# Optimization experiments

Measured on AMD Instinct MI355X. Metric: run time of the kernel, lower is better.

Reference implementation:

```python
import math
import jax
import jax.numpy as jnp
from jax import lax

D_MODEL = 1024
BATCH = 8
SEQ = 2048
DEPTH = 2

GRID_W = 64
CTX_LEN = 256
N_MIXERS = 2
N_MLA = (DEPTH + 1) // 2
N_HYENA = DEPTH // 2

MLA_HEADS = 16
QK_NOPE = 64
QK_ROPE = 32
QK_DIM = QK_NOPE + QK_ROPE
V_HEAD = 64
Q_LORA = 512
KV_LORA = 256
ROPE_THETA = 10000.0
Q_BLOCK = 128

HY_BANDS = 16
HY_POS_DIM = 1 + 2 * HY_BANDS
HY_FILTER_HIDDEN = 64
HY_DECAY_SLOW = math.log(100.0) / 1.5
HY_DECAY_FAST = math.log(100.0) / 0.3
HY_FILTER_INIT = 0.02

D_FF = 2816

EPS = 1e-6
F32 = jnp.float32


def rmsnorm(x, g):
    xf = x.astype(F32)
    y = xf * lax.rsqrt(jnp.mean(xf * xf, axis=-1, keepdims=True) + EPS)
    return (y * g.astype(F32)).astype(x.dtype)


def modulate(h, shift, scale):
    return h * (1 + scale) + shift


def dwconv3(x, w, b):
    xp = jnp.pad(x, ((0, 0), (1, 1), (0, 0)))
    return xp[:, :-2] * w[0] + xp[:, 1:-1] * w[1] + xp[:, 2:] * w[2] + b


def axial_rope_tables(rows):
    row = jnp.repeat(jnp.arange(rows, dtype=F32), GRID_W)
    col = jnp.tile(jnp.arange(GRID_W, dtype=F32), rows)
    half = QK_ROPE // 2
    inv_freq = ROPE_THETA ** (-jnp.arange(0, half, 2, dtype=F32) / half)
    ang_r = row[:, None] * inv_freq
    ang_c = col[:, None] * inv_freq
    ang = jnp.concatenate([ang_r, ang_r, ang_c, ang_c], axis=-1)
    return jnp.cos(ang), jnp.sin(ang)


def apply_axial_rope(x, cos, sin):
    q = QK_ROPE // 4
    xf = x.astype(F32)
    rot = jnp.concatenate([-xf[..., q:2 * q], xf[..., :q], -xf[..., 3 * q:], xf[..., 2 * q:3 * q]], axis=-1)
    return (xf * cos + rot * sin).astype(x.dtype)


def mla_queries(h, w_dq, g_q, w_uq, cos, sin):
    B, L, _ = h.shape
    cq = rmsnorm(h @ w_dq, g_q)
    q = (cq @ w_uq).reshape(B, L, MLA_HEADS, QK_DIM)
    q_nope, q_pe = q[..., :QK_NOPE], q[..., QK_NOPE:]
    if cos is not None:
        q_pe = apply_axial_rope(q_pe, cos[None, :, None, :], sin[None, :, None, :])
    return jnp.concatenate([q_nope, q_pe], axis=-1)


def mla_keys_values(h, w_dkv, g_kv, w_uk, w_uv, cos, sin):
    B, L, _ = h.shape
    kv = h @ w_dkv
    ckv = rmsnorm(kv[..., :KV_LORA], g_kv)
    k_pe = kv[..., KV_LORA:]
    if cos is not None:
        k_pe = apply_axial_rope(k_pe, cos[None], sin[None])
    k_nope = (ckv @ w_uk).reshape(B, L, MLA_HEADS, QK_NOPE)
    v = (ckv @ w_uv).reshape(B, L, MLA_HEADS, V_HEAD)
    k_pe = jnp.broadcast_to(k_pe[:, :, None, :], (B, L, MLA_HEADS, QK_ROPE))
    return jnp.concatenate([k_nope, k_pe], axis=-1), v


def block_attention(q, k, v):
    B, Lq, H, dk = q.shape
    nblk = Lq // Q_BLOCK
    scale = 1.0 / math.sqrt(dk)
    qb = q.reshape(B, nblk, Q_BLOCK, H, dk).transpose(1, 0, 2, 3, 4)

    def one_block(qblk):
        s = jnp.einsum('bqhd,bkhd->bhqk', qblk, k).astype(F32) * scale
        p = jax.nn.softmax(s, axis=-1).astype(v.dtype)
        return jnp.einsum('bhqk,bkhd->bqhd', p, v)

    o = lax.map(one_block, qb)
    return o.transpose(1, 0, 2, 3, 4).reshape(B, Lq, H * v.shape[-1])


def hyena_pos_features(L):
    t = jnp.linspace(0.0, 1.0, L, dtype=F32)
    w = 2.0 * math.pi * jnp.arange(L, dtype=F32) / L
    f = jnp.linspace(1e-4, HY_BANDS - 1, HY_BANDS, dtype=F32)
    z = jnp.concatenate([t[:, None], jnp.cos(w[:, None] * f), -jnp.sin(w[:, None] * f)], axis=-1)
    return t, z


def hyena_filters(L, f_w1, f_b1, f_freq1, f_w2, f_b2, f_freq2, f_w3, decay):
    t, z = hyena_pos_features(L)
    h = jnp.sin(f_freq1.astype(F32) * (z @ f_w1.astype(F32) + f_b1.astype(F32)))
    h = jnp.sin(f_freq2.astype(F32) * (h @ f_w2.astype(F32) + f_b2.astype(F32)))
    h = h @ f_w3.astype(F32)
    window = jnp.exp(-t[:, None] * jnp.abs(decay.astype(F32))[None, :])
    d = h.shape[1] // 2
    return h[:, :d] * window, h[:, d:] * window


def two_sided_fftconv(u, h_fwd, h_bwd):
    L = u.shape[1]
    filt = jnp.concatenate([h_fwd, jnp.zeros((1, h_fwd.shape[1]), F32), h_bwd[1:][::-1]], axis=0)
    filt_f = jnp.fft.rfft(filt, n=2 * L, axis=0)
    u_f = jnp.fft.rfft(u.astype(F32), n=2 * L, axis=1)
    y = jnp.fft.irfft(u_f * filt_f[None], n=2 * L, axis=1)[:, :L]
    return y.astype(u.dtype)


def hyena_mixer(u, w_in, b_in, conv_w, conv_b, f_w1, f_b1, f_freq1, f_w2, f_b2, f_freq2, f_w3, decay, d_bias, w_out, b_out):
    L = u.shape[1]
    z = dwconv3(u @ w_in + b_in, conv_w, conv_b)
    x1, x2, v = jnp.split(z, 3, axis=-1)
    h_fwd, h_bwd = hyena_filters(L, f_w1, f_b1, f_freq1, f_w2, f_b2, f_freq2, f_w3, decay)
    v = v * x2
    y = (two_sided_fftconv(v, h_fwd, h_bwd) + v * d_bias) * x1
    return y @ w_out + b_out


def conv_ffn(h, w_up, conv_w, conv_b, w_down):
    z = dwconv3(h @ w_up, conv_w, conv_b)
    a, g = jnp.split(z, 2, axis=-1)
    return (jax.nn.silu(g) * a) @ w_down


def setup_inputs(seed: int = 0) -> dict:
    key = jax.random.key(seed)
    ks = jax.random.split(key, 40)
    D = D_MODEL

    def nrm(i, shape, scale):
        return jax.random.normal(ks[i], shape, F32) * scale

    def gain(i, shape):
        return 1.0 + nrm(i, shape, 0.05)

    decay_base = jnp.linspace(HY_DECAY_SLOW, HY_DECAY_FAST, D, dtype=F32)
    return {
        'x': nrm(0, (BATCH, SEQ, D), 1.0),
        'c': nrm(1, (BATCH, D), 1.0),
        'ctx': nrm(2, (BATCH, CTX_LEN, D), 1.0),
        'c_ctx': nrm(3, (D,), 1.0),
        'mod_w': nrm(4, (DEPTH, D, 6 * D), D ** -0.5),
        'mod_b': nrm(5, (DEPTH, 6 * D), 0.02),
        'norm_mix_g': gain(6, (DEPTH, D)),
        'norm_ffn_g': gain(7, (DEPTH, D)),
        'mla_w_dq': nrm(8, (N_MLA, D, Q_LORA), D ** -0.5),
        'mla_g_q': gain(9, (N_MLA, Q_LORA)),
        'mla_w_uq': nrm(10, (N_MLA, Q_LORA, MLA_HEADS * QK_DIM), Q_LORA ** -0.5),
        'mla_w_dkv': nrm(11, (N_MLA, D, KV_LORA + QK_ROPE), D ** -0.5),
        'mla_g_kv': gain(12, (N_MLA, KV_LORA)),
        'mla_w_uk': nrm(13, (N_MLA, KV_LORA, MLA_HEADS * QK_NOPE), KV_LORA ** -0.5),
        'mla_w_uv': nrm(14, (N_MLA, KV_LORA, MLA_HEADS * V_HEAD), KV_LORA ** -0.5),
        'mla_w_o': nrm(15, (N_MLA, MLA_HEADS * V_HEAD, D), (MLA_HEADS * V_HEAD) ** -0.5),
        'hy_w_in': nrm(16, (N_HYENA, D, 3 * D), D ** -0.5),
        'hy_b_in': nrm(17, (N_HYENA, 3 * D), 0.02),
        'hy_conv_w': nrm(18, (N_HYENA, 3, 3 * D), 3 ** -0.5),
        'hy_conv_b': nrm(19, (N_HYENA, 3 * D), 0.02),
        'hy_f_w1': nrm(20, (N_HYENA, HY_POS_DIM, HY_FILTER_HIDDEN), HY_POS_DIM ** -0.5),
        'hy_f_b1': nrm(21, (N_HYENA, HY_FILTER_HIDDEN), 0.1),
        'hy_f_freq1': gain(22, (N_HYENA, HY_FILTER_HIDDEN)),
        'hy_f_w2': nrm(23, (N_HYENA, HY_FILTER_HIDDEN, HY_FILTER_HIDDEN), HY_FILTER_HIDDEN ** -0.5),
        'hy_f_b2': nrm(24, (N_HYENA, HY_FILTER_HIDDEN), 0.1),
        'hy_f_freq2': gain(25, (N_HYENA, HY_FILTER_HIDDEN)),
        'hy_f_w3': nrm(26, (N_HYENA, HY_FILTER_HIDDEN, 2 * D), HY_FILTER_INIT),
        'hy_decay': decay_base[None, :] * (1.0 + nrm(27, (N_HYENA, D), 0.05)),
        'hy_d_bias': nrm(28, (N_HYENA, D), 1.0),
        'hy_w_out': nrm(29, (N_HYENA, D, D), D ** -0.5),
        'hy_b_out': nrm(30, (N_HYENA, D), 0.02),
        'ffn_w_up': nrm(31, (DEPTH, D, 2 * D_FF), D ** -0.5),
        'ffn_conv_w': nrm(32, (DEPTH, 3, 2 * D_FF), 3 ** -0.5),
        'ffn_conv_b': nrm(33, (DEPTH, 2 * D_FF), 0.02),
        'ffn_w_down': nrm(34, (DEPTH, D_FF, D), D_FF ** -0.5),
        'final_g': gain(35, (D,)),
    }


def reference(x, c, ctx, c_ctx, mod_w, mod_b, norm_mix_g, norm_ffn_g,
              mla_w_dq, mla_g_q, mla_w_uq, mla_w_dkv, mla_g_kv, mla_w_uk, mla_w_uv, mla_w_o,
              hy_w_in, hy_b_in, hy_conv_w, hy_conv_b, hy_f_w1, hy_f_b1, hy_f_freq1, hy_f_w2, hy_f_b2,
              hy_f_freq2, hy_f_w3, hy_decay, hy_d_bias, hy_w_out, hy_b_out,
              ffn_w_up, ffn_conv_w, ffn_conv_b, ffn_w_down, final_g):
    L = x.shape[1]
    ROWS = L // GRID_W
    cos, sin = axial_rope_tables(ROWS)
    silu_c = jax.nn.silu(c)
    silu_cc = jax.nn.silu(c_ctx)
    h_ctx = ctx
    for i in range(DEPTH):
        last = i == DEPTH - 1
        j = i // N_MIXERS
        mod_x = silu_c @ mod_w[i] + mod_b[i]
        mod_c = silu_cc @ mod_w[i] + mod_b[i]
        sh1, sc1, g1, sh2, sc2, g2 = [m[:, None, :] for m in jnp.split(mod_x, 6, axis=-1)]
        csh1, csc1, cg1, csh2, csc2, cg2 = jnp.split(mod_c, 6, axis=-1)
        hx = modulate(rmsnorm(x, norm_mix_g[i]), sh1, sc1)
        if i % N_MIXERS == 0:
            hc = modulate(rmsnorm(h_ctx, norm_mix_g[i]), csh1, csc1)
            qx = mla_queries(hx, mla_w_dq[j], mla_g_q[j], mla_w_uq[j], cos, sin)
            kx, vx = mla_keys_values(hx, mla_w_dkv[j], mla_g_kv[j], mla_w_uk[j], mla_w_uv[j], cos, sin)
            kc, vc = mla_keys_values(hc, mla_w_dkv[j], mla_g_kv[j], mla_w_uk[j], mla_w_uv[j], None, None)
            ox = block_attention(qx, jnp.concatenate([kc, kx], axis=1), jnp.concatenate([vc, vx], axis=1))
            x = x + g1 * (ox @ mla_w_o[j])
            if not last:
                qc = mla_queries(hc, mla_w_dq[j], mla_g_q[j], mla_w_uq[j], None, None)
                oc = block_attention(qc, kc, vc)
                h_ctx = h_ctx + cg1 * (oc @ mla_w_o[j])
        else:
            hy = (hy_w_in[j], hy_b_in[j], hy_conv_w[j], hy_conv_b[j], hy_f_w1[j], hy_f_b1[j], hy_f_freq1[j],
                  hy_f_w2[j], hy_f_b2[j], hy_f_freq2[j], hy_f_w3[j], hy_decay[j], hy_d_bias[j],
                  hy_w_out[j], hy_b_out[j])
            x = x + g1 * hyena_mixer(hx, *hy)
            if not last:
                hc = modulate(rmsnorm(h_ctx, norm_mix_g[i]), csh1, csc1)
                h_ctx = h_ctx + cg1 * hyena_mixer(hc, *hy)
        ffn = (ffn_w_up[i], ffn_conv_w[i], ffn_conv_b[i], ffn_w_down[i])
        x = x + g2 * conv_ffn(modulate(rmsnorm(x, norm_ffn_g[i]), sh2, sc2), *ffn)
        if not last:
            h_ctx = h_ctx + cg2 * conv_ffn(modulate(rmsnorm(h_ctx, norm_ffn_g[i]), csh2, csc2), *ffn)
    return rmsnorm(x, final_g)
```

## Files before the change

kernel.hip:

```cpp
#include <hip/hip_runtime.h>
#include <hip/hip_cooperative_groups.h>
#include <cstdio>
namespace cg = cooperative_groups;

typedef unsigned short bf16_t;
typedef short bf16x8 __attribute__((ext_vector_type(8)));
typedef float f32x4 __attribute__((ext_vector_type(4)));
typedef float f32x16 __attribute__((ext_vector_type(16)));

#define LDS_BYTES 163840
#define HALF_LDS 81920
#define NPHASE 19

struct P {
  const float *x, *c, *ctx, *c_ctx, *mod_w, *mod_b, *norm_mix_g, *norm_ffn_g;
  const float *w_dq, *g_q, *w_uq, *w_dkv, *g_kv, *w_uk, *w_uv, *w_o;
  const float *hy_w_in, *hy_b_in, *hy_conv_w, *hy_conv_b, *f_w1, *f_b1, *f_freq1, *f_w2, *f_b2, *f_freq2, *f_w3, *hy_decay, *hy_d_bias, *hy_w_out, *hy_b_out;
  const float *ffn_w_up, *ffn_conv_w, *ffn_conv_b, *ffn_w_down, *final_g;
  float* X;
  bf16_t *wt_dq, *wt_dkv, *wt_uq, *wt_uk, *wt_uv, *wt_o, *wt_hin, *wt_hout, *wt_up0, *wt_up1, *wt_dn0, *wt_dn1;
  float *modv, *rq, *rkv, *modp;
  unsigned* bar;
  bf16_t *wt_f3, *h2bf, *X16;
  bf16_t *Rf, *kpe, *hxc, *cq, *kv, *Q, *Kn, *Vt, *act, *x1h, *vvT, *Yp;
// ... 272 lines not shown
  const int lane = get_tid() & 63, wv = get_tid() >> 6;
  const float* g = p.norm_mix_g;
  for (int idx = get_bid() * 256 + get_tid(); idx < 110592; idx += VGRID * 256) {
    const int lr = idx / 6144; const int n = idx - lr * 6144; const int layer = lr / 9;
    p.modv[idx] = p.modp[idx] + p.modp[110592 + idx] + p.modp[2 * 110592 + idx] + p.modp[3 * 110592 + idx] + p.mod_b[layer * 6144 + n];
  }
  for (int r = (get_bid() * 4 + wv) * 2; r < 18432; r += VGRID * 8) {
    const int b = r / 2304, pp = r - b * 2304;
    const float* src; const float* mv;
    if (pp < 256) { src = p.ctx + ((size_t)b * 256 + pp) * 1024; mv = p.modp + (size_t)8 * 6144; }
    else { src = p.x + ((size_t)b * 2048 + pp - 256) * 1024; mv = p.modp + (size_t)b * 6144; }
    normmod_row2<true>(src, g, mv, mv + 1024, p.hxc + (size_t)r * 1024, lane, p.mod_b);
  }
}
__device__ __forceinline__ void phase_normmod_x(CP& p, const float* g, int layer, int chunk) {
  const int lane = get_tid() & 63, wv = get_tid() >> 6;
  for (int r = (get_bid() * 4 + wv) * 2; r < 16384; r += VGRID * 8) {
    const int b = r >> 11;
    const float* mv = p.modv + (size_t)(layer * 9 + b) * 6144 + chunk * 1024;
    normmod_row2<false, true>(p.X16 + (size_t)r * 1024, g, mv, mv + 1024, p.hxc + (size_t)r * 1024, lane);
  }
}
__device__ __forceinline__ void phase_final_norm(CP& p) {
  const int lane = get_tid() & 63, wv = get_tid() >> 6;
  for (int r = get_bid() * 4 + wv; r < 16384; r += VGRID * 4) {
    const bf16_t* srow = p.X16 + (size_t)r * 1024;
    float* row = p.X + (size_t)r * 1024;
    f32x4 v[4]; float ss = 0.f;
#pragma unroll
    for (int i = 0; i < 4; ++i) { v[i] = ld4_bf16(srow + lane * 4 + 256 * i); ss += v[i][0] * v[i][0] + v[i][1] * v[i][1] + v[i][2] * v[i][2] + v[i][3] * v[i][3]; }
    ss = wave_sum(ss);
    const float rr = rsqrtf(ss * (1.0f / 1024.0f) + 1e-6f);
#pragma unroll
    for (int i = 0; i < 4; ++i) {
      const int k = lane * 4 + 256 * i;
      const f32x4 g4 = *(const f32x4*)(p.final_g + k);
      f32x4 o; o[0] = v[i][0] * rr * g4[0]; o[1] = v[i][1] * rr * g4[1]; o[2] = v[i][2] * rr * g4[2]; o[3] = v[i][3] * rr * g4[3];
      *(f32x4*)(row + k) = o;
    }
  }
}

__device__ __forceinline__ void phase_rowstat(CP& p) {
  const int lane = get_tid() & 63, wv = get_tid() >> 6;
  for (int r = get_bid() * 4 + wv; r < 18432; r += VGRID * 4) {
    const int b = r / 2304, pp = r - b * 2304;
    const bf16_t* kvr = p.kv + (size_t)r * 288;
    {
      const uint2 u = *(const uint2*)(kvr + lane * 4);
      const float a0 = bf2f((bf16_t)(u.x & 0xffff)), a1 = bf2f((bf16_t)(u.x >> 16)), a2 = bf2f((bf16_t)(u.y & 0xffff)), a3 = bf2f((bf16_t)(u.y >> 16));
      float ss = a0 * a0 + a1 * a1 + a2 * a2 + a3 * a3;
      ss = wave_sum(ss);
      if (lane == 0) p.rkv[r] = rsqrtf(ss * (1.0f / 256.0f) + 1e-6f);
    }
    {
      const int i = lane & 31;
      const float xv = bf2f(kvr[256 + i]);
      const float ov = __shfl_xor(xv, 8);
      float res = xv;
      if (pp >= 256) {
        const int t = pp - 256;
        const int quarter = i >> 3, idx = i & 7;
        const float pos = (quarter < 2) ? (float)(t >> 6) : (float)(t & 63);
        const float inv = exp2f(-(float)idx * (13.287712379549449f / 8.0f));
        const float ang = pos * inv;
        const float cs = __cosf(ang), sn = __sinf(ang);
        res = xv * cs + ((quarter & 1) ? ov : -ov) * sn;
      }
      if (lane < 32) p.kpe[(size_t)r * 32 + i] = f2bf(res);
    }
    if (pp >= 256) {
      const int xr = b * 2048 + pp - 256;
      const uint4 u = *(const uint4*)(p.cq + (size_t)xr * 512 + lane * 8);
      const unsigned uu[4] = {u.x, u.y, u.z, u.w};
      float ss = 0.f;
#pragma unroll
      for (int j = 0; j < 4; ++j) { const float a = bf2f((bf16_t)(uu[j] & 0xffff)), bb = bf2f((bf16_t)(uu[j] >> 16)); ss += a * a + bb * bb; }
      ss = wave_sum(ss);
      if (lane == 0) p.rq[xr] = rsqrtf(ss * (1.0f / 512.0f) + 1e-6f);
    }
  }
}

struct EpiStore {
  static constexpr int KIND = 0;
  bf16_t* out; int ld; int ostride; const float* rs;
  __device__ __forceinline__ void c4(int g, int rig, int col, f32x4 v) const {
    const size_t row = (size_t)g * ostride + rig;
    const float s = rs ? rs[row] : 1.f;
    uint2 u; u.x = pack2(v[0] * s, v[1] * s); u.y = pack2(v[2] * s, v[3] * s);
    *(uint2*)(out + row * ld + col) = u;
  }
};
struct EpiVt {
  static constexpr int KIND = 1;
  bf16_t* out; const float* rs;
  __device__ __forceinline__ void r4(int g, int rig, int col, f32x4 v) const {
    const size_t row = (size_t)g * 2304 + rig;
    const f32x4 s = *(const f32x4*)(rs + row);
    uint2 u; u.x = pack2(v[0] * s[0], v[1] * s[1]); u.y = pack2(v[2] * s[2], v[3] * s[3]);
    *(uint2*)(out + ((size_t)g * 1024 + col) * 2304 + rig) = u;
  }
};
struct EpiFilt {
  static constexpr int KIND = 1;
  bf16_t* Rf; const float* decay;
  __device__ __forceinline__ void r4(int g, int rig, int col, f32x4 v) const {
    const int c = col & 1023; const bool bwd = col >= 1024;
    const float dec = fabsf(decay[c]);
    bf16_t* rp = Rf + (size_t)c * 4096;
#pragma unroll
    for (int j = 0; j < 4; ++j) {
      const int t = rig + j;
      const float val = v[j] * __expf(-(float)t * (1.0f / 2047.0f) * dec);
      if (!bwd) rp[2048 - t] = f2bf(val);
      else if (t > 0) rp[2048 + t] = f2bf(val);
      else rp[0] = 0;
    }
  }
};
template <bool BASE_F32>
struct EpiResid {
  static constexpr int KIND = 0;
  bf16_t* X16; const void* base; const float* gate; const float* bias;
  __device__ __forceinline__ void c4(int g, int rig, int col, f32x4 v) const {
    const size_t o = ((size_t)g * 2048 + rig) * 1024 + col;
    f32x4 bs;
    if (BASE_F32) bs = *(const f32x4*)((const float*)base + o);
    else {
      const uint2 u = *(const uint2*)((const bf16_t*)base + o);
      bs[0] = bf2f((bf16_t)(u.x & 0xffff)); bs[1] = bf2f((bf16_t)(u.x >> 16)); bs[2] = bf2f((bf16_t)(u.y & 0xffff)); bs[3] = bf2f((bf16_t)(u.y >> 16));
    }
    const f32x4 gt = *(const f32x4*)(gate + (size_t)g * 6144 + col);
    f32x4 bi = {0.f, 0.f, 0.f, 0.f};
    if (bias) bi = *(const f32x4*)(bias + col);
    f32x4 r;
#pragma unroll
    for (int j = 0; j < 4; ++j) r[j] = bs[j] + gt[j] * (v[j] + bi[j]);
    uint2 w; w.x = pack2(r[0], r[1]); w.y = pack2(r[2], r[3]);
    *(uint2*)(X16 + o) = w;
  }
};
template <int MODE>
struct EpiConv {
  static constexpr int KIND = 2;
  const float* cw; const float* cb; int NC; const float* pre_bias;
  bf16_t* o0; bf16_t* o1;
  __device__ __forceinline__ int norig(int nt, int cl) const {
    if (MODE == 0) return (cl >> 6) * 2816 + nt * 64 + (cl & 63);
    if (nt < 8) return nt * 128 + cl;
    return 1024 + (cl >> 6) * 1024 + (nt - 8) * 64 + (cl & 63);
  }
  typedef float f32x2_t __attribute__((ext_vector_type(2)));
  static __device__ __forceinline__ f32x2_t ldz(const bf16_t* Z, int row, int col) {
    const unsigned u = *(const unsigned*)(Z + row * 132 + col);
    f32x2_t r; r[0] = __uint_as_float(u << 16); r[1] = __uint_as_float(u & 0xffff0000u); return r;
  }
  template <class F>
  __device__ __forceinline__ void finish(const bf16_t* Z, int g, int rig0, int nt, F&& pre) const {
    typedef f32x2_t f32x2;
    const int tid = get_tid();
    if (MODE == 0 || nt < 8) {
      if (MODE == 0) {
        const int f2 = (tid & 31) * 2, q8 = tid >> 5;
        const int q0 = 1 + 16 * q8, q1 = (q0 + 16 < 127) ? q0 + 16 : 127;
        const int na = norig(nt, f2), ng = norig(nt, 64 + f2);
        const f32x2 a0 = *(const f32x2*)(cw + na), a1 = *(const f32x2*)(cw + NC + na), a2 = *(const f32x2*)(cw + 2 * NC + na), ab = *(const f32x2*)(cb + na);
        const f32x2 g0 = *(const f32x2*)(cw + ng), g1 = *(const f32x2*)(cw + NC + ng), g2 = *(const f32x2*)(cw + 2 * NC + ng), gb = *(const f32x2*)(cb + ng);
        pre();
        f32x2 am = ldz(Z, q0 - 1, f2), ac = ldz(Z, q0, f2);
        f32x2 gm = ldz(Z, q0 - 1, 64 + f2), gc = ldz(Z, q0, 64 + f2);
#pragma unroll 2
        for (int pl = q0; pl < q1; ++pl) {
          const f32x2 an = ldz(Z, pl + 1, f2), gn = ldz(Z, pl + 1, 64 + f2);
          const int pos = rig0 + pl;
          if (pos < 2048) {
            const f32x2 av = a0 * am + a1 * ac + a2 * an + ab;
            const f32x2 gv = g0 * gm + g1 * gc + g2 * gn + gb;
            const float s0 = av[0] * gv[0] * __builtin_amdgcn_rcpf(1.f + __expf(-gv[0]));
            const float s1 = av[1] * gv[1] * __builtin_amdgcn_rcpf(1.f + __expf(-gv[1]));
            *(unsigned*)(o0 + ((size_t)g * 2048 + pos) * 2816 + nt * 64 + f2) = pack2(s0, s1);
          }
          am = ac; ac = an; gm = gc; gc = gn;
        }
      } else {
        const int cl = (tid & 63) * 2, q = tid >> 6;
        const int p0 = 1 + 32 * q, p1 = (p0 + 32 < 127) ? p0 + 32 : 127;
        const int na = norig(nt, cl);
        const f32x2 a0 = *(const f32x2*)(cw + na), a1 = *(const f32x2*)(cw + NC + na), a2 = *(const f32x2*)(cw + 2 * NC + na), ab = *(const f32x2*)(cb + na);
        pre();
        f32x2 am = ldz(Z, p0 - 1, cl), ac = ldz(Z, p0, cl);
#pragma unroll 2
        for (int pl = p0; pl < p1; ++pl) {
          const f32x2 an = ldz(Z, pl + 1, cl);
          const int pos = rig0 + pl;
          if (pos < 2048) {
            const f32x2 av = a0 * am + a1 * ac + a2 * an + ab;
            *(unsigned*)(o0 + ((size_t)g * 2048 + pos) * 1024 + nt * 128 + cl) = pack2(av[0], av[1]);
          }
          am = ac; ac = an;
        }
      }
    } else {
      pre();
      const int pl = tid & 127, fh = tid >> 7;
      const int pos = rig0 + pl;
// ... 27 lines not shown
  if (v < voff) v += ((voff - v + grid - 1) / grid) * grid;
  const int swz = (fr >> 1) & 7;
  bool pre_issued = false;
  for (; v < voff + ntiles; v += grid) {
    const int w = v - voff;
    int mt, nt;
    if (w < full * 8 * NT) { const int sr = w / (8 * NT), rem = w - sr * 8 * NT; nt = rem >> 3; mt = sr * 8 + (rem & 7); }
    else { const int w2 = w - full * 8 * NT, rl = MT - full * 8; nt = w2 / rl; mt = full * 8 + (w2 - nt * rl); }
    unsigned ap[4], bp[4];
#pragma unroll
    for (int i = 0; i < 4; ++i) {
      const int r = (tid >> 3) + 64 * i;
      const int cs = tid & 7;
      const int c = ((cs ^ ((r >> 1) & 7)) << 3);
      const int sub = 2 * mt + (r >> 7);
      const int g = sub / tpg, ti = sub - g * tpg;
      int rig = ti * step - halo + (r & 127); rig = rig < 0 ? 0 : (rig > grows - 1 ? grows - 1 : rig);
      ap[i] = (unsigned)((g * a_gstride + a_goff + rig) * lda + c);
      int br = nt * 256 + r; br = br > N - 1 ? N - 1 : br;
      bp[i] = (unsigned)(br * K + c);
    }
    const bool have_next = false;
    f32x4 acc[4][8];
#pragma unroll
    for (int m = 0; m < 4; ++m)
#pragma unroll
      for (int n = 0; n < 8; ++n) acc[m][n] = (f32x4){0.f, 0.f, 0.f, 0.f};
    if (!pre_issued) {
#pragma unroll
      for (int i = 0; i < 4; ++i) { GLDS16(A + (size_t)ap[i], smem + tid * 16 + i * 8192); GLDS16(Bt + (size_t)bp[i], smem + 32768 + tid * 16 + i * 8192); }
    }
    pre_issued = have_next;
    for (int st = 0; st < ns; ++st) {
      asm volatile("s_waitcnt vmcnt(0)" ::: "memory");
      __builtin_amdgcn_s_barrier();
      asm volatile("" ::: "memory");
      if (st + 1 < ns) {
        char* nb = smem + ((st + 1) & 1) * 65536;
        const int ko = (st + 1) * 64;
#pragma unroll
        for (int i = 0; i < 4; ++i) { GLDS16(A + (size_t)(ap[i] + ko), nb + tid * 16 + i * 8192); GLDS16(Bt + (size_t)(bp[i] + ko), nb + 32768 + tid * 16 + i * 8192); }
      }
      const char* sa = smem + (st & 1) * 65536 + (wr * 64 + fr) * 128;
      const char* sb = smem + (st & 1) * 65536 + 32768 + (wc * 128 + fr) * 128;
      bf16x8 afA[4], afB[4], bfb[2][2];
#pragma unroll
      for (int m = 0; m < 4; ++m) afA[m] = *(const bf16x8*)(sa + m * 2048 + ((fq ^ swz) << 4));
#pragma unroll
      for (int n = 0; n < 2; ++n) bfb[0][n] = *(const bf16x8*)(sb + n * 2048 + ((fq ^ swz) << 4));
#pragma unroll
      for (int gq = 0; gq < 8; ++gq) {
        const int ks = gq >> 2, nh = gq & 3;
        if (gq < 7) {
          const int ks2 = (gq + 1) >> 2, nh2 = (gq + 1) & 3;
#pragma unroll
          for (int n = 0; n < 2; ++n) bfb[(gq + 1) & 1][n] = *(const bf16x8*)(sb + (nh2 * 2 + n) * 2048 + (((ks2 * 4 + fq) ^ swz) << 4));
        }
        if (gq == 3) {
#pragma unroll
          for (int m = 0; m < 4; ++m) afB[m] = *(const bf16x8*)(sa + m * 2048 + (((4 + fq) ^ swz) << 4));
        }
        __builtin_amdgcn_sched_barrier(0);
#pragma unroll
        for (int m = 0; m < 4; ++m)
#pragma unroll
          for (int n = 0; n < 2; ++n) {
            const bf16x8 av = ks ? afB[m] : afA[m];
            acc[m][nh * 2 + n] = SWAP ? __builtin_amdgcn_mfma_f32_16x16x32_bf16(bfb[gq & 1][n], av, acc[m][nh * 2 + n], 0, 0, 0)
                                      : __builtin_amdgcn_mfma_f32_16x16x32_bf16(av, bfb[gq & 1][n], acc[m][nh * 2 + n], 0, 0, 0);
          }
      }
    }
    __syncthreads();
    const int te = get_tid512();
    const int fr_e = te & 15, fq_e = (te & 63) >> 4, wr_e = te >> 7, wc_e = (te >> 6) & 1;
    const int sub = 2 * mt + (wr_e >> 1);
    const int g = sub / tpg, ti = sub - g * tpg;
    const int rig0 = ti * step - halo;
    const int rw = (wr_e & 1) * 64;
    if constexpr (Epi::KIND == 0) {
#pragma unroll
      for (int m = 0; m < 4; ++m) {
        const int rig = rig0 + rw + m * 16 + fr_e;
#pragma unroll
        for (int n = 0; n < 8; ++n) {
          const int col = nt * 256 + wc_e * 128 + n * 16 + fq_e * 4;
          if (col < N) epi.c4(g, rig, col, acc[m][n]);
        }
      }
    } else if constexpr (Epi::KIND == 1) {
#pragma unroll
      for (int m = 0; m < 4; ++m) {
        const int rig = rig0 + rw + m * 16 + fq_e * 4;
#pragma unroll
        for (int n = 0; n < 8; ++n) {
          const int col = nt * 256 + wc_e * 128 + n * 16 + fr_e;
          if (col < N) epi.r4(g, rig, col, acc[m][n]);
        }
      }
    } else {
      bf16_t* Zw = (bf16_t*)smem + ((wr_e >> 1) * 2 + wc_e) * (128 * 132);
      const int nt2w = nt * 2 + wc_e;
#pragma unroll
      for (int n = 0; n < 8; ++n) {
        const int cl = n * 16 + fq_e * 4;
        f32x4 b4 = {0.f, 0.f, 0.f, 0.f};
        if (epi.pre_bias) b4 = *(const f32x4*)(epi.pre_bias + epi.norig(nt2w, cl));
#pragma unroll
        for (int m = 0; m < 4; ++m) {
          const int rl = rw + m * 16 + fr_e;
          const int pos = rig0 + rl;
          const bool ok = pos >= 0 && pos < grows;
          f32x4 vv = acc[m][n] + b4;
          if (!ok) vv = (f32x4){0.f, 0.f, 0.f, 0.f};
          uint2 u; u.x = pack2(vv[0], vv[1]); u.y = pack2(vv[2], vv[3]);
          *(uint2*)(Zw + rl * 132 + cl) = u;
        }
      }
      __syncthreads();
      {
        auto no_pre = []() {};
        const bf16_t* Zr = (const bf16_t*)smem + ((wr_e >> 1) * 2) * (128 * 132);
        epi.finish(Zr, g, rig0, nt * 2, no_pre);
        epi.finish(Zr + 128 * 132, g, rig0, nt * 2 + 1, no_pre);
      }
      __syncthreads();
    }
    asm volatile("s_waitcnt vmcnt(0)" ::: "memory");
    __syncthreads();
  }
}

__device__ __forceinline__ void phase_attn(CP& p, char* smem, int vid0, int grid) {
  bf16_t* Ks = (bf16_t*)smem;
  bf16_t* Vs = (bf16_t*)(smem + 64 * 104 * 2);
  const int tid = get_tid(), lane = tid & 63, w = tid >> 6, r = lane & 31, hh = lane >> 5;
  const float cs = 1.4426950408889634f * 0.10206207261596577f;
  for (int it = vid0; it < 2048; it += grid) {
    const int qt = it & 15, h = (it >> 4) & 15, b = it >> 8;
    const int t = qt * 128 + w * 32 + r;
    const size_t xrow = (size_t)b * 2048 + t;
    const bf16_t* qp = p.Q + xrow * 1536 + h * 96;
    bf16x8 qf[6];
#pragma unroll
    for (int kk = 0; kk < 4; ++kk) qf[kk] = *(const bf16x8*)(qp + 16 * kk + 8 * hh);
#pragma unroll
    for (int part = 0; part < 2; ++part) {
      const bf16_t* pp = qp + 64 + 16 * part;
      const bf16x8 mine = *(const bf16x8*)(pp + 8 * hh), oth = *(const bf16x8*)(pp + 8 * (1 - hh));
      const float posf = part == 0 ? (float)(t >> 6) : (float)(t & 63);
      union { unsigned u[4]; bf16x8 v; } o;
      float res[8];
#pragma unroll
      for (int j = 0; j < 8; ++j) {
        const float inv = exp2f(-(float)j * (13.287712379549449f / 8.0f));
        const float ang = posf * inv;
        const float c = __cosf(ang), s = __sinf(ang);
        const float m = bf2f((bf16_t)mine[j]), ov = bf2f((bf16_t)oth[j]);
        res[j] = m * c + (hh ? ov : -ov) * s;
      }
#pragma unroll
      for (int j = 0; j < 4; ++j) o.u[j] = pack2(res[2 * j], res[2 * j + 1]);
      qf[4 + part] = o.v;
    }
    f32x16 oacc[2];
#pragma unroll
    for (int i = 0; i < 16; ++i) { oacc[0][i] = 0.f; oacc[1][i] = 0.f; }
    float mrun = -INFINITY, lrun = 0.f;
    const size_t kvrow0 = (size_t)b * 2304;
    const bf16_t* kn_base = p.Kn + kvrow0 * 1024 + h * 64;
// ... 166 lines not shown
        uint2 u; u.x = pack2(y0, y1); u.y = pack2(y2, y3);
        *(uint2*)(p.Yp + (size_t)c * 16384 + b * 2048 + n1 * 64 + n2) = u;
      }
  }
}

__device__ __forceinline__ void phase_transmul(CP& p, char* smem) {
  bf16_t* tl = (bf16_t*)smem;
  const int tid = get_tid();
  for (int it = get_bid(); it < 4096; it += VGRID) {
    const int ct = it & 15, rt = it >> 4;
    const int c0 = ct * 64, r0 = rt * 64;
    __syncthreads();
#pragma unroll
    for (int i = 0; i < 2; ++i) {
      const int ci = tid + 256 * i; const int cc = ci >> 3, ch = ci & 7;
      const uint4 u = *(const uint4*)(p.Yp + (size_t)(c0 + cc) * 16384 + r0 + ch * 8);
      unsigned* d = (unsigned*)(tl + cc * 66 + ch * 8);
      d[0] = u.x; d[1] = u.y; d[2] = u.z; d[3] = u.w;
    }
    __syncthreads();
    const int row = tid >> 2, cq = tid & 3;
    const bf16_t* xp = p.x1h + (size_t)(r0 + row) * 1024 + c0 + cq * 16;
    const uint4 xa = *(const uint4*)xp, xb = *(const uint4*)(xp + 8);
    const unsigned xs[8] = {xa.x, xa.y, xa.z, xa.w, xb.x, xb.y, xb.z, xb.w};
    unsigned o[8];
#pragma unroll
    for (int j = 0; j < 8; ++j) {
      const float y0 = bf2f(tl[(cq * 16 + 2 * j) * 66 + row]) * bf2f((bf16_t)(xs[j] & 0xffff));
      const float y1 = bf2f(tl[(cq * 16 + 2 * j + 1) * 66 + row]) * bf2f((bf16_t)(xs[j] >> 16));
      o[j] = pack2(y0, y1);
    }
    bf16_t* op = p.hxc + (size_t)(r0 + row) * 1024 + c0 + cq * 16;
    uint4 oa; oa.x = o[0]; oa.y = o[1]; oa.z = o[2]; oa.w = o[3];
    uint4 ob; ob.x = o[4]; ob.y = o[5]; ob.z = o[6]; ob.w = o[7];
    *(uint4*)op = oa; *(uint4*)(op + 8) = ob;
  }
}

__global__ void __launch_bounds__(512, 2) mega(P p_arg) {
  __shared__ __attribute__((aligned(16))) char smem[LDS_BYTES];
  cg::grid_group grid = cg::this_grid();
  const int G = gridDim.x;
  CP* pp = (CP*)__builtin_amdgcn_kernarg_segment_ptr();
  const int ph0 = pp->ph0, ph1 = pp->ph1;
  volatile LAS unsigned* xst = (volatile LAS unsigned*)(smem + LDS_BYTES - 16);
  if (threadIdx.x == 0) { xst[0] = 0u; xst[1] = 0u; }
  __syncthreads();
  const XcdBarrier xb = xcd_barrier_post(pp->bar, xst);
  if (ph0 <= 0 && 0 < ph1) {
    asm volatile("" : "+s"(pp));
    CP& p = *pp;
    const int bid = get_rbid();
    const int vid0 = (G & 7) ? bid : ((bid & 7) * (G >> 3) + (bid >> 3));
    const int hb = get_hb();
    char* smem_h = smem + hb * HALF_LDS; (void)smem_h;
    const float* mv0 = p.modv; const float* mv1 = p.modv + (size_t)9 * 6144;
    (void)mv0; (void)mv1; (void)vid0;
    phase_prep(p, smem_h);
    if (0 + 1 < ph1) { if (ph1 > 1000) grid.sync(); else xcd_barrier(xb); }
  }
  if (ph0 <= 1 && 1 < ph1) {
    asm volatile("" : "+s"(pp));
    CP& p = *pp;
    const int bid = get_rbid();
    const int vid0 = (G & 7) ? bid : ((bid & 7) * (G >> 3) + (bid >> 3));
    const int hb = get_hb();
    char* smem_h = smem + hb * HALF_LDS; (void)smem_h;
    const float* mv0 = p.modv; const float* mv1 = p.modv + (size_t)9 * 6144;
    (void)mv0; (void)mv1; (void)vid0;
    phase_normmod_kv(p);
    if (1 + 1 < ph1) { if (ph1 > 1000) grid.sync(); else xcd_barrier(xb); }
  }
  if (ph0 <= 2 && 2 < ph1) {
    asm volatile("" : "+s"(pp));
    CP& p = *pp;
    const int bid = get_rbid();
    const int vid0 = (G & 7) ? bid : ((bid & 7) * (G >> 3) + (bid >> 3));
    const int hb = get_hb();
    char* smem_h = smem + hb * HALF_LDS; (void)smem_h;
    const float* mv0 = p.modv; const float* mv1 = p.modv + (size_t)9 * 6144;
    (void)mv0; (void)mv1; (void)vid0;
    {
        EpiStore e1{p.cq, 512, 2048, nullptr};
        gemm_job<true>(smem, p.hxc, 1024, p.wt_dq, 1024, 512, 16, 2304, 256, 128, 0, 2048, 128, 0, vid0, G, e1);
        EpiStore e2{p.kv, 288, 2304, nullptr};
        gemm_job<true>(smem, p.hxc, 1024, p.wt_dkv, 1024, 288, 18, 2304, 0, 128, 0, 2304, 144, 64 * 2, vid0, G, e2);
        EpiFilt e3{p.Rf, p.hy_decay};
        gemm_job<false>(smem, p.h2bf, 64, p.wt_f3, 64, 2048, 16, 0, 0, 128, 0, 2048, 16, 64 * 2 + 72 * 2, vid0, G, e3);
      }
    if (2 + 1 < ph1) { if (ph1 > 1000) grid.sync(); else xcd_barrier(xb); }
  }
  if (ph0 <= 3 && 3 < ph1) {
    asm volatile("" : "+s"(pp));
    CP& p = *pp;
    const int bid = get_rbid();
    const int vid0 = (G & 7) ? bid : ((bid & 7) * (G >> 3) + (bid >> 3));
    const int hb = get_hb();
    char* smem_h = smem + hb * HALF_LDS; (void)smem_h;
    const float* mv0 = p.modv; const float* mv1 = p.modv + (size_t)9 * 6144;
    (void)mv0; (void)mv1; (void)vid0;
    phase_rowstat(p);
    if (3 + 1 < ph1) { if (ph1 > 1000) grid.sync(); else xcd_barrier(xb); }
  }
  if (ph0 <= 4 && 4 < ph1) {
    asm volatile("" : "+s"(pp));
    CP& p = *pp;
    const int bid = get_rbid();
    const int vid0 = (G & 7) ? bid : ((bid & 7) * (G >> 3) + (bid >> 3));
    const int hb = get_hb();
    char* smem_h = smem + hb * HALF_LDS; (void)smem_h;
    const float* mv0 = p.modv; const float* mv1 = p.modv + (size_t)9 * 6144;
    (void)mv0; (void)mv1; (void)vid0;
    {
        EpiStore e1{p.Q, 1536, 2048, p.rq};
        gemm_job<true>(smem, p.cq, 512, p.wt_uq, 512, 1536, 16, 2048, 0, 128, 0, 2048, 128, 0, vid0, G, e1);
        EpiStore e2{p.Kn, 1024, 2304, p.rkv};
        gemm_job<true>(smem, p.kv, 288, p.wt_uk, 256, 1024, 18, 2304, 0, 128, 0, 2304, 144, 64 * 6, vid0, G, e2);
        EpiVt e3{p.Vt, p.rkv};
        gemm_job<false>(smem, p.kv, 288, p.wt_uv, 256, 1024, 18, 2304, 0, 128, 0, 2304, 144, 64 * 6 + 72 * 4, vid0, G, e3);
      }
    if (4 + 1 < ph1) { if (ph1 > 1000) grid.sync(); else xcd_barrier(xb); }
  }
  if (ph0 <= 5 && 5 < ph1) {
    asm volatile("" : "+s"(pp));
    CP& p = *pp;
    const int bid = get_rbid();
    const int vid0 = (G & 7) ? bid : ((bid & 7) * (G >> 3) + (bid >> 3));
    const int hb = get_hb();
    char* smem_h = smem + hb * HALF_LDS; (void)smem_h;
    const float* mv0 = p.modv; const float* mv1 = p.modv + (size_t)9 * 6144;
    (void)mv0; (void)mv1; (void)vid0;
    phase_attn(p, smem_h, 2 * vid0 + hb, 2 * G);
    if (5 + 1 < ph1) { if (ph1 > 1000) grid.sync(); else xcd_barrier(xb); }
  }
  if (ph0 <= 6 && 6 < ph1) {
    asm volatile("" : "+s"(pp));
    CP& p = *pp;
    const int bid = get_rbid();
    const int vid0 = (G & 7) ? bid : ((bid & 7) * (G >> 3) + (bid >> 3));
    const int hb = get_hb();
    char* smem_h = smem + hb * HALF_LDS; (void)smem_h;
    const float* mv0 = p.modv; const float* mv1 = p.modv + (size_t)9 * 6144;
    (void)mv0; (void)mv1; (void)vid0;
    {
        EpiResid<true> e{p.X16, p.x, mv0 + 2 * 1024, nullptr};
        gemm_job<true>(smem, p.hxc, 1024, p.wt_o, 1024, 1024, 16, 2048, 0, 128, 0, 2048, 128, 0, vid0, G, e);
      }
    if (6 + 1 < ph1) { if (ph1 > 1000) grid.sync(); else xcd_barrier(xb); }
  }
  if (ph0 <= 7 && 7 < ph1) {
    asm volatile("" : "+s"(pp));
    CP& p = *pp;
    const int bid = get_rbid();
    const int vid0 = (G & 7) ? bid : ((bid & 7) * (G >> 3) + (bid >> 3));
    const int hb = get_hb();
    char* smem_h = smem + hb * HALF_LDS; (void)smem_h;
    const float* mv0 = p.modv; const float* mv1 = p.modv + (size_t)9 * 6144;
    (void)mv0; (void)mv1; (void)vid0;
    phase_normmod_x(p, p.norm_ffn_g, 0, 3);
    if (7 + 1 < ph1) { if (ph1 > 1000) grid.sync(); else xcd_barrier(xb); }
  }
  if (ph0 <= 8 && 8 < ph1) {
    asm volatile("" : "+s"(pp));
    CP& p = *pp;
    const int bid = get_rbid();
    const int vid0 = (G & 7) ? bid : ((bid & 7) * (G >> 3) + (bid >> 3));
    const int hb = get_hb();
    char* smem_h = smem + hb * HALF_LDS; (void)smem_h;
    const float* mv0 = p.modv; const float* mv1 = p.modv + (size_t)9 * 6144;
    (void)mv0; (void)mv1; (void)vid0;
    {
        EpiConv<0> e{p.ffn_conv_w, p.ffn_conv_b, 5632, nullptr, p.act, nullptr};
        gemm_job<true>(smem, p.hxc, 1024, p.wt_up0, 1024, 5632, 17, 2048, 0, 126, 1, 2048, 136, 0, vid0, G, e);
      }
    if (8 + 1 < ph1) { if (ph1 > 1000) grid.sync(); else xcd_barrier(xb); }
  }
  if (ph0 <= 9 && 9 < ph1) {
    asm volatile("" : "+s"(pp));
    CP& p = *pp;
    const int bid = get_rbid();
    const int vid0 = (G & 7) ? bid : ((bid & 7) * (G >> 3) + (bid >> 3));
    const int hb = get_hb();
    char* smem_h = smem + hb * HALF_LDS; (void)smem_h;
    const float* mv0 = p.modv; const float* mv1 = p.modv + (size_t)9 * 6144;
    (void)mv0; (void)mv1; (void)vid0;
    {
        EpiResid<false> e{p.X16, p.X16, mv0 + 5 * 1024, nullptr};
        gemm_job<true>(smem, p.act, 2816, p.wt_dn0, 2816, 1024, 16, 2048, 0, 128, 0, 2048, 128, 0, vid0, G, e);
      }
    if (9 + 1 < ph1) { if (ph1 > 1000) grid.sync(); else xcd_barrier(xb); }
  }
  if (ph0 <= 10 && 10 < ph1) {
    asm volatile("" : "+s"(pp));
    CP& p = *pp;
    const int bid = get_rbid();
    const int vid0 = (G & 7) ? bid : ((bid & 7) * (G >> 3) + (bid >> 3));
    const int hb = get_hb();
    char* smem_h = smem + hb * HALF_LDS; (void)smem_h;
    const float* mv0 = p.modv; const float* mv1 = p.modv + (size_t)9 * 6144;
// ... 60 lines not shown
    CP& p = *pp;
    const int bid = get_rbid();
    const int vid0 = (G & 7) ? bid : ((bid & 7) * (G >> 3) + (bid >> 3));
    const int hb = get_hb();
    char* smem_h = smem + hb * HALF_LDS; (void)smem_h;
    const float* mv0 = p.modv; const float* mv1 = p.modv + (size_t)9 * 6144;
    (void)mv0; (void)mv1; (void)vid0;
    phase_normmod_x(p, p.norm_ffn_g + 1024, 1, 3);
    if (15 + 1 < ph1) { if (ph1 > 1000) grid.sync(); else xcd_barrier(xb); }
  }
  if (ph0 <= 16 && 16 < ph1) {
    asm volatile("" : "+s"(pp));
    CP& p = *pp;
    const int bid = get_rbid();
    const int vid0 = (G & 7) ? bid : ((bid & 7) * (G >> 3) + (bid >> 3));
    const int hb = get_hb();
    char* smem_h = smem + hb * HALF_LDS; (void)smem_h;
    const float* mv0 = p.modv; const float* mv1 = p.modv + (size_t)9 * 6144;
    (void)mv0; (void)mv1; (void)vid0;
    {
        EpiConv<0> e{p.ffn_conv_w + (size_t)3 * 5632, p.ffn_conv_b + 5632, 5632, nullptr, p.act, nullptr};
        gemm_job<true>(smem, p.hxc, 1024, p.wt_up1, 1024, 5632, 17, 2048, 0, 126, 1, 2048, 136, 0, vid0, G, e);
      }
    if (16 + 1 < ph1) { if (ph1 > 1000) grid.sync(); else xcd_barrier(xb); }
  }
  if (ph0 <= 17 && 17 < ph1) {
    asm volatile("" : "+s"(pp));
    CP& p = *pp;
    const int bid = get_rbid();
    const int vid0 = (G & 7) ? bid : ((bid & 7) * (G >> 3) + (bid >> 3));
    const int hb = get_hb();
    char* smem_h = smem + hb * HALF_LDS; (void)smem_h;
    const float* mv0 = p.modv; const float* mv1 = p.modv + (size_t)9 * 6144;
    (void)mv0; (void)mv1; (void)vid0;
    {
        EpiResid<false> e{p.X16, p.X16, mv1 + 5 * 1024, nullptr};
        gemm_job<true>(smem, p.act, 2816, p.wt_dn1, 2816, 1024, 16, 2048, 0, 128, 0, 2048, 128, 0, vid0, G, e);
      }
    if (17 + 1 < ph1) { if (ph1 > 1000) grid.sync(); else xcd_barrier(xb); }
  }
  if (ph0 <= 18 && 18 < ph1) {
    asm volatile("" : "+s"(pp));
    CP& p = *pp;
    const int bid = get_rbid();
    const int vid0 = (G & 7) ? bid : ((bid & 7) * (G >> 3) + (bid >> 3));
    const int hb = get_hb();
    char* smem_h = smem + hb * HALF_LDS; (void)smem_h;
    const float* mv0 = p.modv; const float* mv1 = p.modv + (size_t)9 * 6144;
    (void)mv0; (void)mv1; (void)vid0;
    phase_final_norm(p);
    if (18 + 1 < ph1) { if (ph1 > 1000) grid.sync(); else xcd_barrier(xb); }
  }
}

extern "C" void kernel_launch(void* const* d_in, const int* in_sizes, int n_in, void* d_out, int out_size, void* d_ws, size_t ws_size, hipStream_t stream) {
  static int grid_blocks = 0;
  if (!grid_blocks) {
    int dev = 0, cus = 0, per_cu = 0;
    hipGetDevice(&dev);
    hipDeviceGetAttribute(&cus, hipDeviceAttributeMultiprocessorCount, dev);
    hipOccupancyMaxActiveBlocksPerMultiprocessor(&per_cu, (const void*)mega, 512, 0);
    per_cu = 1;
    grid_blocks = cus * per_cu;
  }
  P p{};
  const float** in = (const float**)&p;
  for (int i = 0; i < 36; ++i) in[i] = (const float*)d_in[i];
  p.X = (float*)d_out;
  char* ws = (char*)d_ws; size_t off = 0;
  auto take = [&](size_t bytes) { char* r = ws + off; off += (bytes + 255) & ~(size_t)255; return r; };
  p.wt_dq = (bf16_t*)take((size_t)512 * 1024 * 2);
  p.wt_dkv = (bf16_t*)take((size_t)288 * 1024 * 2);
  p.wt_uq = (bf16_t*)take((size_t)1536 * 512 * 2);
  p.wt_uk = (bf16_t*)take((size_t)1024 * 256 * 2);
  p.wt_uv = (bf16_t*)take((size_t)1024 * 256 * 2);
  p.wt_o = (bf16_t*)take((size_t)1024 * 1024 * 2);
  p.wt_hin = (bf16_t*)take((size_t)3072 * 1024 * 2);
  p.wt_hout = (bf16_t*)take((size_t)1024 * 1024 * 2);
  p.wt_up0 = (bf16_t*)take((size_t)5632 * 1024 * 2);
  p.wt_up1 = (bf16_t*)take((size_t)5632 * 1024 * 2);
  p.wt_dn0 = (bf16_t*)take((size_t)1024 * 2816 * 2);
  p.wt_dn1 = (bf16_t*)take((size_t)1024 * 2816 * 2);
  p.modv = (float*)take((size_t)2 * 9 * 6144 * 4);
  p.rq = (float*)take((size_t)16384 * 4);
  p.rkv = (float*)take((size_t)18432 * 4);
  p.modp = (float*)take((size_t)4 * 110592 * 4);
  p.bar = (unsigned*)take((size_t)XCD_BAR_WORDS * 4);
  p.wt_f3 = (bf16_t*)take((size_t)2048 * 64 * 2);
  p.h2bf = (bf16_t*)take((size_t)2048 * 64 * 2);
  p.Rf = (bf16_t*)take((size_t)1024 * 4096 * 2);
  p.kpe = (bf16_t*)take((size_t)18432 * 32 * 2);
  p.hxc = (bf16_t*)take((size_t)18432 * 1024 * 2);
  const size_t ubase = off;
  p.cq = (bf16_t*)take((size_t)16384 * 512 * 2);
  p.kv = (bf16_t*)take((size_t)18432 * 288 * 2);
  p.Q = (bf16_t*)take((size_t)16384 * 1536 * 2);
  p.Kn = (bf16_t*)take((size_t)18432 * 1024 * 2);
  p.Vt = (bf16_t*)take((size_t)18432 * 1024 * 2);
  const size_t uend1 = off;
  p.X16 = (bf16_t*)(ws + ubase + (size_t)104857600);
  off = ubase;
  p.act = (bf16_t*)take((size_t)16384 * 2816 * 2);
  off = ubase;
  p.x1h = (bf16_t*)take((size_t)16384 * 1024 * 2);
  p.vvT = (bf16_t*)take((size_t)16384 * 1024 * 2);
  p.Yp = (bf16_t*)take((size_t)16384 * 1024 * 2);
  if (uend1 > ws_size) { fprintf(stderr, "workspace too small: need %zu have %zu\n", uend1, ws_size); return; }
  p.ph0 = 0; p.ph1 = NPHASE;
  if (hipMemsetAsync(p.bar, 0, (size_t)XCD_BAR_WORDS * 4, stream) != hipSuccess) { fprintf(stderr, "memset failed\n"); return; }
  void* args[] = {&p};
  hipError_t e = hipLaunchCooperativeKernel((const void*)mega, dim3(grid_blocks), dim3(512), args, 0, stream);
  if (e != hipSuccess) fprintf(stderr, "cooperative launch failed: %s (grid %d)\n", hipGetErrorString(e), grid_blocks);
}
```

Measured before the change: 1.704 ms.

## Fuse row-stat RMS partials and key RoPE into down-projection epilogue, drop rowstat phase

The down-projection GEMM epilogues (cq and kv) now compute per-row partial sums of squares per column tile and write them to slot buffers. The same epilogue also applies axial RoPE to the rope columns and writes kpe directly. The separate rowstat phase and its grid barrier are removed. The up-projection epilogues sum the partials and compute rsqrt on the fly. This saves one full pass over cq/kv plus one cross-XCD barrier, at the cost of extra epilogue work, shuffles and larger partial buffers.

```diff
diff --git a/kernel.hip b/kernel.hip
--- a/kernel.hip
+++ b/kernel.hip
@@ -378,22 +378,67 @@
   }
 }
 
+template <int NP>
 struct EpiStore {
-  static constexpr int KIND = 0;
-  bf16_t* out; int ld; int ostride; const float* rs;
+  static constexpr int KIND = 0; static constexpr bool ROWSUM = false;
+  bf16_t* out; int ld; int ostride; const float* part; int pstride; float inv_n;
   __device__ __forceinline__ void c4(int g, int rig, int col, f32x4 v) const {
     const size_t row = (size_t)g * ostride + rig;
-    const float s = rs ? rs[row] : 1.f;
+    float s = 1.f;
+    if (NP > 0) {
+      float t = 0.f;
+#pragma unroll
+      for (int q = 0; q < NP; ++q) t += part[(size_t)q * pstride + row];
+      s = rsqrtf(t * inv_n + 1e-6f);
+    }
     uint2 u; u.x = pack2(v[0] * s, v[1] * s); u.y = pack2(v[2] * s, v[3] * s);
     *(uint2*)(out + row * ld + col) = u;
+  }
+};
+struct EpiDown {
+  static constexpr int KIND = 0; static constexpr bool ROWSUM = true;
+  bf16_t* out; int ld; int ostride; float* part; int nslots; bf16_t* kpe; int ropecol;
+  __device__ __forceinline__ float c4(int g, int rig, int col, f32x4 v) const {
+    const size_t row = (size_t)g * ostride + rig;
+    if (kpe && col >= ropecol) {
+      const int i0 = col - ropecol;
+      f32x4 o = v;
+      const float p0 = __shfl_xor(v[0], 32), p1 = __shfl_xor(v[1], 32), p2 = __shfl_xor(v[2], 32), p3 = __shfl_xor(v[3], 32);
+      const float pv[4] = {p0, p1, p2, p3};
+      if (rig >= 256) {
+        const int t = rig - 256;
+        const int quarter = i0 >> 3;
+        const float pos = (quarter < 2) ? (float)(t >> 6) : (float)(t & 63);
+#pragma unroll
+        for (int j = 0; j < 4; ++j) {
+          const int idx = (i0 & 7) + j;
+          const float inv = exp2f(-(float)idx * (13.287712379549449f / 8.0f));
+          const float ang = pos * inv;
+          const float cs = __cosf(ang), sn = __sinf(ang);
+          o[j] = v[j] * cs + ((quarter & 1) ? pv[j] : -pv[j]) * sn;
+        }
+      }
+      uint2 u; u.x = pack2(o[0], o[1]); u.y = pack2(o[2], o[3]);
+      *(uint2*)(kpe + row * 32 + i0) = u;
+      return 0.f;
+    }
+    uint2 u; u.x = pack2(v[0], v[1]); u.y = pack2(v[2], v[3]);
+    *(uint2*)(out + row * ld + col) = u;
+    return v[0] * v[0] + v[1] * v[1] + v[2] * v[2] + v[3] * v[3];
+  }
+  __device__ __forceinline__ void rowsum(int g, int rig, int slot, float ss) const {
+    if (slot < nslots) part[(size_t)slot * ((size_t)8 * ostride) + (size_t)g * ostride + rig] = ss;
   }
 };
 struct EpiVt {
   static constexpr int KIND = 1;
-  bf16_t* out; const float* rs;
+  bf16_t* out; const float* part;
   __device__ __forceinline__ void r4(int g, int rig, int col, f32x4 v) const {
     const size_t row = (size_t)g * 2304 + rig;
-    const f32x4 s = *(const f32x4*)(rs + row);
+    const f32x4 t = *(const f32x4*)(part + row) + *(const f32x4*)(part + 18432 + row);
+    f32x4 s;
+#pragma unroll
+    for (int j = 0; j < 4; ++j) s[j] = rsqrtf(t[j] * (1.0f / 256.0f) + 1e-6f);
     uint2 u; u.x = pack2(v[0] * s[0], v[1] * s[1]); u.y = pack2(v[2] * s[2], v[3] * s[3]);
     *(uint2*)(out + ((size_t)g * 1024 + col) * 2304 + rig) = u;
   }
@@ -417,7 +462,7 @@
 };
 template <bool BASE_F32>
 struct EpiResid {
-  static constexpr int KIND = 0;
+  static constexpr int KIND = 0; static constexpr bool ROWSUM = false;
   bf16_t* X16; const void* base; const float* gate; const float* bias;
   __device__ __forceinline__ void c4(int g, int rig, int col, f32x4 v) const {
     const size_t o = ((size_t)g * 2048 + rig) * 1024 + col;
@@ -611,10 +656,21 @@
 #pragma unroll
       for (int m = 0; m < 4; ++m) {
         const int rig = rig0 + rw + m * 16 + fr_e;
-#pragma unroll
-        for (int n = 0; n < 8; ++n) {
-          const int col = nt * 256 + wc_e * 128 + n * 16 + fq_e * 4;
-          if (col < N) epi.c4(g, rig, col, acc[m][n]);
+        if constexpr (Epi::ROWSUM) {
+          float ss = 0.f;
+#pragma unroll
+          for (int n = 0; n < 8; ++n) {
+            const int col = nt * 256 + wc_e * 128 + n * 16 + fq_e * 4;
+            if (col < N) ss += epi.c4(g, rig, col, acc[m][n]);
+          }
+          ss += __shfl_xor(ss, 16); ss += __shfl_xor(ss, 32);
+          if (fq_e == 0) epi.rowsum(g, rig, nt * 2 + wc_e, ss);
+        } else {
+#pragma unroll
+          for (int n = 0; n < 8; ++n) {
+            const int col = nt * 256 + wc_e * 128 + n * 16 + fq_e * 4;
+            if (col < N) epi.c4(g, rig, col, acc[m][n]);
+          }
         }
       }
     } else if constexpr (Epi::KIND == 1) {
@@ -947,27 +1003,15 @@
     const float* mv0 = p.modv; const float* mv1 = p.modv + (size_t)9 * 6144;
     (void)mv0; (void)mv1; (void)vid0;
     {
-        EpiStore e1{p.cq, 512, 2048, nullptr};
+        EpiDown e1{p.cq, 512, 2048, p.rq, 4, nullptr, 1 << 30};
         gemm_job<true>(smem, p.hxc, 1024, p.wt_dq, 1024, 512, 16, 2304, 256, 128, 0, 2048, 128, 0, vid0, G, e1);
-        EpiStore e2{p.kv, 288, 2304, nullptr};
+        EpiDown e2{p.kv, 288, 2304, p.rkv, 2, p.kpe, 256};
         gemm_job<true>(smem, p.hxc, 1024, p.wt_dkv, 1024, 288, 18, 2304, 0, 128, 0, 2304, 144, 64 * 2, vid0, G, e2);
         EpiFilt e3{p.Rf, p.hy_decay};
         gemm_job<false>(smem, p.h2bf, 64, p.wt_f3, 64, 2048, 16, 0, 0, 128, 0, 2048, 16, 64 * 2 + 72 * 2, vid0, G, e3);
       }
     if (2 + 1 < ph1) { if (ph1 > 1000) grid.sync(); else xcd_barrier(xb); }
   }
-  if (ph0 <= 3 && 3 < ph1) {
-    asm volatile("" : "+s"(pp));
-    CP& p = *pp;
-    const int bid = get_rbid();
-    const int vid0 = (G & 7) ? bid : ((bid & 7) * (G >> 3) + (bid >> 3));
-    const int hb = get_hb();
-    char* smem_h = smem + hb * HALF_LDS; (void)smem_h;
-    const float* mv0 = p.modv; const float* mv1 = p.modv + (size_t)9 * 6144;
-    (void)mv0; (void)mv1; (void)vid0;
-    phase_rowstat(p);
-    if (3 + 1 < ph1) { if (ph1 > 1000) grid.sync(); else xcd_barrier(xb); }
-  }
   if (ph0 <= 4 && 4 < ph1) {
     asm volatile("" : "+s"(pp));
     CP& p = *pp;
@@ -978,9 +1022,9 @@
     const float* mv0 = p.modv; const float* mv1 = p.modv + (size_t)9 * 6144;
     (void)mv0; (void)mv1; (void)vid0;
     {
-        EpiStore e1{p.Q, 1536, 2048, p.rq};
+        EpiStore<4> e1{p.Q, 1536, 2048, p.rq, 16384, 1.0f / 512.0f};
         gemm_job<true>(smem, p.cq, 512, p.wt_uq, 512, 1536, 16, 2048, 0, 128, 0, 2048, 128, 0, vid0, G, e1);
-        EpiStore e2{p.Kn, 1024, 2304, p.rkv};
+        EpiStore<2> e2{p.Kn, 1024, 2304, p.rkv, 18432, 1.0f / 256.0f};
         gemm_job<true>(smem, p.kv, 288, p.wt_uk, 256, 1024, 18, 2304, 0, 128, 0, 2304, 144, 64 * 6, vid0, G, e2);
         EpiVt e3{p.Vt, p.rkv};
         gemm_job<false>(smem, p.kv, 288, p.wt_uv, 256, 1024, 18, 2304, 0, 128, 0, 2304, 144, 64 * 6 + 72 * 4, vid0, G, e3);
@@ -1207,8 +1251,8 @@
   p.wt_dn0 = (bf16_t*)take((size_t)1024 * 2816 * 2);
   p.wt_dn1 = (bf16_t*)take((size_t)1024 * 2816 * 2);
   p.modv = (float*)take((size_t)2 * 9 * 6144 * 4);
-  p.rq = (float*)take((size_t)16384 * 4);
-  p.rkv = (float*)take((size_t)18432 * 4);
+  p.rq = (float*)take((size_t)4 * 16384 * 4);
+  p.rkv = (float*)take((size_t)2 * 18432 * 4);
   p.modp = (float*)take((size_t)4 * 110592 * 4);
   p.bar = (unsigned*)take((size_t)XCD_BAR_WORDS * 4);
   p.wt_f3 = (bf16_t*)take((size_t)2048 * 64 * 2);
```

Result: no change. 1.690 ms (-0.8%).
